# Kernel tuning notes

Measured on AMD Instinct MI355X. Metric: run time of the kernel, lower is better.

## Reference

```python
import jax, jax.numpy as jnp
from jax import lax

D_MODEL = 2048
BATCH = 1
SEQ = 16384
DEPTH = 4
DEC_BATCH = 32
DEC_SEQ = 64
PAST_LEN = 4096

CHUNK = 64
N_MIXERS = 3
N_A = (DEPTH + 2) // 3
N_B = (DEPTH + 1) // 3
N_C = DEPTH // 3
NORM_EPS = 1e-5
D_FF = 4 * D_MODEL

ATTN_HEADS = 32
ATTN_KV_HEADS = 4
ATTN_GROUP = ATTN_HEADS // ATTN_KV_HEADS
HEAD_DIM = D_MODEL // ATTN_HEADS
WINDOW = 128
WINDOW_CHUNKS = WINDOW // CHUNK
ROT_DIM = HEAD_DIM // 4
ROPE_THETA = 500000.0
QKV_DIM = (ATTN_HEADS + 2 * ATTN_KV_HEADS) * HEAD_DIM

RET_HEADS = 8
RET_DK = D_MODEL // RET_HEADS
RET_DV = 2 * RET_DK
RET_THETA = 10000.0
RET_GN_EPS = 1e-5
RET_IN_DIM = 2 * RET_HEADS * RET_DK + 2 * RET_HEADS * RET_DV

RWKV_HS = 64
RWKV_HEADS = D_MODEL // RWKV_HS
DECAY_LORA = 96
AAA_LORA = 96
GATE_LORA = 256
RWKV_GN_EPS = 64e-5


f32 = jnp.float32


def rmsnorm(x, g):
    xf = x.astype(f32)
    y = xf * lax.rsqrt(jnp.mean(xf * xf, axis=-1, keepdims=True) + NORM_EPS)
    return (y * g).astype(x.dtype)


def rope(x, pos, rot_dim, theta):
    half = rot_dim // 2
    inv = theta ** (-jnp.arange(half, dtype=f32) / half)
    ang = pos.astype(f32)[:, None] * inv[None, :]
    cos = jnp.cos(ang)[:, None, :]
    sin = jnp.sin(ang)[:, None, :]
    xf = x.astype(f32)
    x1, x2 = xf[..., :half], xf[..., half:rot_dim]
    out = jnp.concatenate([x1 * cos - x2 * sin, x2 * cos + x1 * sin, xf[..., rot_dim:]], axis=-1)
    return out.astype(x.dtype)


def sq_relu_mlp(h, w_up, w_down):
    return jnp.square(jax.nn.relu(h @ w_up)) @ w_down


def attn_qkv(h, w_qkv, pos):
    B, T, _ = h.shape
    qkv = h @ w_qkv
    qd, kd = ATTN_HEADS * HEAD_DIM, ATTN_KV_HEADS * HEAD_DIM
    q = qkv[..., :qd].reshape(B, T, ATTN_HEADS, HEAD_DIM)
    k = qkv[..., qd:qd + kd].reshape(B, T, ATTN_KV_HEADS, HEAD_DIM)
    v = qkv[..., qd + kd:].reshape(B, T, ATTN_KV_HEADS, HEAD_DIM)
    return rope(q, pos, ROT_DIM, ROPE_THETA), rope(k, pos, ROT_DIM, ROPE_THETA), v


def sink_attend(q, k, v, sinks, mask):
    s = jnp.einsum('bnqkgd,bnskd->bnkgqs', q, k).astype(f32) * (HEAD_DIM ** -0.5)
    if mask is not None:
        s = jnp.where(mask, s, -jnp.inf)
    sink = jnp.broadcast_to(sinks.astype(f32).reshape(ATTN_KV_HEADS, ATTN_GROUP, 1, 1), s.shape[:-1] + (1,))
    p = jax.nn.softmax(jnp.concatenate([s, sink], axis=-1), axis=-1)[..., :-1]
    return jnp.einsum('bnkgqs,bnskd->bnqkgd', p.astype(v.dtype), v)


def attn_prompt(h, w_qkv, sinks, w_o):
    B, T, _ = h.shape
    nc = T // CHUNK
    q, k, v = attn_qkv(h, w_qkv, jnp.arange(T))
    qc = q.reshape(B, nc, CHUNK, ATTN_KV_HEADS, ATTN_GROUP, HEAD_DIM)

    def band(x):
        xp = jnp.concatenate([jnp.zeros((B, WINDOW, ATTN_KV_HEADS, HEAD_DIM), x.dtype), x], axis=1)
        xp = xp.reshape(B, nc + WINDOW_CHUNKS, CHUNK, ATTN_KV_HEADS, HEAD_DIM)
        return jnp.concatenate([xp[:, j:j + nc] for j in range(WINDOW_CHUNKS + 1)], axis=2)

    kb, vb = band(k), band(v)
    key_chunk = jnp.arange(nc)[:, None] + jnp.arange((WINDOW_CHUNKS + 1) * CHUNK)[None, :] // CHUNK - WINDOW_CHUNKS
    mask = (key_chunk >= 0)[None, :, None, None, None, :]
    o = sink_attend(qc, kb, vb, sinks, mask).reshape(B, T, ATTN_HEADS * HEAD_DIM)
    return o @ w_o, k[:, -WINDOW:], v[:, -WINDOW:]


def attn_sample(h, cache_k, cache_v, w_qkv, sinks, w_o):
    B, T, _ = h.shape
    q, k, v = attn_qkv(h, w_qkv, PAST_LEN + jnp.arange(T))
    k_all = jnp.concatenate([cache_k.astype(k.dtype), k], axis=1)
    v_all = jnp.concatenate([cache_v.astype(v.dtype), v], axis=1)
    qc = q.reshape(B, 1, T, ATTN_KV_HEADS, ATTN_GROUP, HEAD_DIM)
    o = sink_attend(qc, k_all[:, None], v_all[:, None], sinks, None).reshape(B, T, ATTN_HEADS * HEAD_DIM)
    return o @ w_o, k_all[:, -WINDOW:], v_all[:, -WINDOW:]


def ret_project(h, w_in, pos):
    B, T, _ = h.shape
    proj = h @ w_in
    qd, vd = RET_HEADS * RET_DK, RET_HEADS * RET_DV
    q = proj[..., :qd].reshape(B, T, RET_HEADS, RET_DK)
    k = proj[..., qd:2 * qd].reshape(B, T, RET_HEADS, RET_DK)
    v = proj[..., 2 * qd:2 * qd + vd].reshape(B, T, RET_HEADS, RET_DV)
    g = proj[..., 2 * qd + vd:]
    q = rope(q, pos, RET_DK, RET_THETA)
    k = rope(k, pos, RET_DK, RET_THETA) * (RET_DK ** -0.5)
    return q, k, v, g


def retention_chunk(S, q, k, v):
    L = q.shape[1]
    lg = jnp.log1p(-jnp.exp2(-5.0 - jnp.arange(RET_HEADS, dtype=f32)))
    idx = jnp.arange(L, dtype=f32)
    diff = idx[:, None] - idx[None, :]
    decay = jnp.where(diff >= 0, jnp.exp(lg[:, None, None] * jnp.maximum(diff, 0.0)[None]), 0.0)
    qf, kf, vf = q.astype(f32), k.astype(f32), v.astype(f32)
    scores = jnp.einsum('blhd,bmhd->bhlm', qf, kf) * decay[None]
    xi = jnp.exp(lg[None, :] * (idx + 1.0)[:, None])
    zeta = jnp.exp(lg[None, :] * (L - 1.0 - idx)[:, None])
    o = jnp.einsum('bhlm,bmhe->blhe', scores, vf) + jnp.einsum('blhd,bhde->blhe', qf * xi[None, :, :, None], S)
    S_new = jnp.exp(lg * L)[None, :, None, None] * S + jnp.einsum('blhd,blhe->bhde', kf * zeta[None, :, :, None], vf)
    return S_new, o


def ret_output(o, g, gn_w, w_o):
    B, T = o.shape[:2]
    mu = jnp.mean(o, axis=-1, keepdims=True)
    var = jnp.mean(jnp.square(o - mu), axis=-1, keepdims=True)
    on = ((o - mu) * lax.rsqrt(var + RET_GN_EPS)).reshape(B, T, RET_HEADS * RET_DV) * gn_w
    return (jax.nn.silu(g.astype(f32)) * on).astype(g.dtype) @ w_o


def retention_prompt(h, w_in, gn_w, w_o):
    B, T, _ = h.shape
    nc = T // CHUNK
    q, k, v, g = ret_project(h, w_in, jnp.arange(T))
    to_chunks = lambda x: jnp.moveaxis(x.reshape((B, nc, CHUNK) + x.shape[2:]), 1, 0)
    S0 = jnp.zeros((B, RET_HEADS, RET_DK, RET_DV), f32)
    S, o = lax.scan(lambda s, qkv: retention_chunk(s, *qkv), S0, (to_chunks(q), to_chunks(k), to_chunks(v)))
    o = jnp.moveaxis(o, 0, 1).reshape(B, T, RET_HEADS, RET_DV)
    return ret_output(o, g, gn_w, w_o), S.astype(h.dtype)


def retention_sample(h, S_prev, w_in, gn_w, w_o):
    T = h.shape[1]
    q, k, v, g = ret_project(h, w_in, PAST_LEN + jnp.arange(T))
    S, o = retention_chunk(S_prev.astype(f32), q, k, v)
    return ret_output(o, g, gn_w, w_o), S.astype(S_prev.dtype)


def rwkv_mix(h, shift_prev, S0, mu, w_rkv, w_o, w0, w1, w2, a0, a1, a2, g1, g2, k_k, k_a, r_k, ln_w, ln_b):
    B, T, D = h.shape
    x_prev = jnp.concatenate([shift_prev[:, None].astype(h.dtype), h[:, :-1]], axis=1)
    xx = x_prev - h
    lerp = lambda i: h + xx * mu[i]
    r = lerp(0) @ w_rkv[0]
    k = lerp(2) @ w_rkv[1]
    v = lerp(3) @ w_rkv[2]
    w_log = -jax.nn.softplus(-(w0 + jnp.tanh(lerp(1) @ w1) @ w2).astype(f32)) - 0.5
    a = jax.nn.sigmoid((a0 + (lerp(4) @ a1) @ a2).astype(f32))
    g = jax.nn.sigmoid(lerp(5) @ g1) @ g2
    heads = lambda x: x.astype(f32).reshape(B, T, RWKV_HEADS, RWKV_HS)
    per_head = lambda p: p.astype(f32).reshape(RWKV_HEADS, RWKV_HS)
    r, k, v, a = heads(r), heads(k), heads(v), heads(a)
    decay = jnp.exp(-jnp.exp(heads(w_log)))
    kk = k * per_head(k_k)
    kk = kk / jnp.maximum(jnp.sqrt(jnp.sum(kk * kk, axis=-1, keepdims=True)), 1e-12)
    k = k * (1.0 + (a - 1.0) * per_head(k_a))

    def step(S, inp):
        r_t, k_t, v_t, w_t, kk_t, a_t = inp
        S = (S * w_t[:, :, None, :]
             + jnp.einsum('bhvk,bhk->bhv', S, -kk_t)[..., None] * (kk_t * a_t)[:, :, None, :]
             + v_t[..., None] * k_t[:, :, None, :])
        return S, jnp.einsum('bhvk,bhk->bhv', S, r_t)

    xs = tuple(jnp.moveaxis(t, 1, 0) for t in (r, k, v, decay, kk, a))
    S, o = lax.scan(step, S0.astype(f32), xs)
    o = jnp.moveaxis(o, 0, 1)
    mu_o = jnp.mean(o, axis=-1, keepdims=True)
    var_o = jnp.mean(jnp.square(o - mu_o), axis=-1, keepdims=True)
    on = ((o - mu_o) * lax.rsqrt(var_o + RWKV_GN_EPS)).reshape(B, T, D) * ln_w + ln_b
    bonus = (jnp.sum(r * k * r_k.astype(f32), axis=-1, keepdims=True) * v).reshape(B, T, D)
    out = ((on + bonus) * g.astype(f32)).astype(h.dtype) @ w_o
    return out, h[:, -1], S.astype(S0.dtype)


def setup_inputs(seed: int = 0) -> dict:
    key = jax.random.key(seed)
    ks = iter(jax.random.split(key, 48))

    def nrm(shape, scale):
        return jax.random.normal(next(ks), shape, f32) * scale

    def gain(shape):
        return 1.0 + nrm(shape, 0.02)

    D = D_MODEL
    return {
        'x_prompt': nrm((BATCH, SEQ, D), 1.0),
        'x_sample': nrm((DEC_BATCH, DEC_SEQ, D), 1.0),
        'cache_attn_k': nrm((N_A, DEC_BATCH, WINDOW, ATTN_KV_HEADS, HEAD_DIM), 1.0),
        'cache_attn_v': nrm((N_A, DEC_BATCH, WINDOW, ATTN_KV_HEADS, HEAD_DIM), 1.0),
        'state_ret': nrm((N_B, DEC_BATCH, RET_HEADS, RET_DK, RET_DV), 1.0),
        'state_rwkv': nrm((N_C, DEC_BATCH, RWKV_HEADS, RWKV_HS, RWKV_HS), 0.2),
        'state_rwkv_shift': nrm((N_C, DEC_BATCH, D), 1.0),
        'norm_mix': gain((DEPTH, D)),
        'norm_mlp': gain((DEPTH, D)),
        'norm_final': gain((D,)),
        'attn_w_qkv': nrm((N_A, D, QKV_DIM), D ** -0.5),
        'attn_sinks': nrm((N_A, ATTN_HEADS), 1.0),
        'attn_w_o': nrm((N_A, ATTN_HEADS * HEAD_DIM, D), (ATTN_HEADS * HEAD_DIM) ** -0.5),
        'ret_w_in': nrm((N_B, D, RET_IN_DIM), D ** -0.5),
        'ret_gn_w': gain((N_B, RET_HEADS * RET_DV)),
        'ret_w_o': nrm((N_B, RET_HEADS * RET_DV, D), (RET_HEADS * RET_DV) ** -0.5),
        'rwkv_mu': jax.random.uniform(next(ks), (N_C, 6, D), f32),
        'rwkv_w_rkv': nrm((N_C, 3, D, D), D ** -0.5),
        'rwkv_w_o': nrm((N_C, D, D), D ** -0.5),
        'rwkv_w0': -2.0 + nrm((N_C, D), 0.5),
        'rwkv_w1': nrm((N_C, D, DECAY_LORA), D ** -0.5),
        'rwkv_w2': nrm((N_C, DECAY_LORA, D), 0.5 * DECAY_LORA ** -0.5),
        'rwkv_a0': nrm((N_C, D), 0.1),
# ... rest of the reference not shown
```

## Files before the change

kernel.hip:

```cpp
#include <hip/hip_runtime.h>
#include <cstdio>
#include <cstdint>

#ifndef MK_PER_PHASE
#define MK_PER_PHASE 0
#endif

#define GAS __attribute__((address_space(1)))
#define LAS __attribute__((address_space(3)))
#define DI __device__ __forceinline__
typedef unsigned short bf16_t;
typedef short bf16x8 __attribute__((ext_vector_type(8)));
typedef short s16x4 __attribute__((ext_vector_type(4)));
typedef float f32x2 __attribute__((ext_vector_type(2)));
typedef float f32x4 __attribute__((ext_vector_type(4)));
typedef float f32x16 __attribute__((ext_vector_type(16)));
typedef unsigned u32x2 __attribute__((ext_vector_type(2)));
typedef unsigned u32x4 __attribute__((ext_vector_type(4)));
typedef __bf16 bf16x2_t __attribute__((ext_vector_type(2)));
typedef GAS unsigned gu32;

DI unsigned pk2(float lo, float hi) { f32x2 v = {lo, hi}; bf16x2_t b = __builtin_convertvector(v, bf16x2_t); return __builtin_bit_cast(unsigned, b); }
DI float bf2f(unsigned short u) { return __builtin_bit_cast(float, (unsigned)u << 16); }
DI float bflo(unsigned u) { return __builtin_bit_cast(float, u << 16); }
// ... 427 lines not shown
    unsigned* bar; unsigned x;
    volatile LAS unsigned* st;
};

__device__ __forceinline__ XcdBarrier xcd_barrier_post(unsigned* bar, volatile LAS unsigned* st, int wave_id) {
    XcdBarrier b; b.bar = bar; b.x = xb_xcc_id(); b.st = st;
    if (wave_id == 0 && lane_now() == 0) (void)xb_add(&bar[XB_XCNT(b.x)], 1u);
    return b;
}
__device__ __forceinline__ void xcd_barrier_complete(unsigned* bar, unsigned x, unsigned& nloc, unsigned& nx) {
    const unsigned G = gridDim.x * gridDim.y * gridDim.z;
    unsigned sum, cnt, mine, sp = 0u;
    for (;;) {
        sum = 0u; cnt = 0u; mine = 0u;
#pragma unroll
        for (unsigned j = 0; j < 16; ++j) { const unsigned c = xb_ld(&bar[XB_XCNT(j)]); sum += c; cnt += (c > 0u) ? 1u : 0u; mine = (j == x) ? c : mine; }
        if (sum == G) break;
        __builtin_amdgcn_s_sleep(1);
        if ((++sp & 255u) == 0u) { if (xb_ld(&bar[XB_TMO])) break; if (sp > XB_SPIN_CAP) { atomicAdd(&bar[XB_TMO], 1u); break; } }
    }
    nloc = mine > 0u ? mine : 1u; nx = cnt > 0u ? cnt : 1u;
}

__device__ __forceinline__ void xcd_barrier(const XcdBarrier& b, int wave_id) {
    asm volatile("s_waitcnt vmcnt(0)" ::: "memory");
    __syncthreads();
    if (wave_id == 0 && lane_now() == 0) {
        unsigned* bar = b.bar;
        __builtin_amdgcn_s_waitcnt(0);
        unsigned nloc = b.st[0], nx = b.st[1];
        if (nloc == 0u) { xcd_barrier_complete(bar, b.x, nloc, nx); b.st[0] = nloc; b.st[1] = nx; }
        const unsigned old = xb_add(&bar[XB_XSUB(b.x)], 1u);
        const unsigned gen = old / nloc;
        if (old + 1u == (gen + 1u) * nloc) {
            __builtin_amdgcn_fence(__ATOMIC_RELEASE, "agent");
            asm volatile("s_waitcnt vmcnt(0)" ::: "memory");
            const unsigned og = xb_add(&bar[XB_TOP], 1u);
            const unsigned tg = og / nx;
            if (og + 1u == (tg + 1u) * nx) xb_add(&bar[XB_TOPGEN], 1u);
            else XB_SPIN(xb_ld(&bar[XB_TOPGEN]) == tg, bar);
            __builtin_amdgcn_fence(__ATOMIC_ACQUIRE, "agent");
            xb_add(&bar[XB_XGEN(b.x)], 1u);
            asm volatile("s_waitcnt vmcnt(0)" ::: "memory");
        } else {
            XB_SPIN(xb_ld(&bar[XB_XGEN(b.x)]) == gen, bar);
            __builtin_amdgcn_fence(__ATOMIC_ACQUIRE, "agent");
            asm volatile("s_waitcnt vmcnt(0)" ::: "memory");
        }
    }
    __syncthreads();
}
struct WG { LAS unsigned char* lds; int tid, lane, wave, gw, ngw, G, bid; };

DI void convert_w(const WG& w, const float* W, int Kv, int Nv, bf16_t* WT, int Kp, int Np, const float* gain = nullptr, int b0 = 0, int nb = 0) {
    const int nkt = Kp / 128, nnt = Np / 128, ntile = nkt * nnt; if (nb == 0) nb = w.G;
    if (w.bid < b0) return;
    int tile = w.bid - b0; if (tile >= ntile) return;
    int tid = w.tid; asm volatile("" : "+v"(tid)); const int lane = tid & 63, wv = tid >> 6;
    f32x4 r0[8], r1[8], r2[8], r3[8]; float g0[8], g1[8], g2[8], g3[8]; int it = 0;
#define CW_LOAD(dst, gd, tl) { const int k0_ = ((tl) / nnt) * 128, n0_ = ((tl) % nnt) * 128; _Pragma("unroll") for (int i = 0; i < 8; ++i) { const int k = k0_ + 16 * wv + 2 * i + (lane >> 5), n = n0_ + 4 * (lane & 31); \
        f32x4 x_ = (f32x4){0.f, 0.f, 0.f, 0.f}; float g_ = 1.f; if (k < Kv && n < Nv) { x_ = *(const f32x4*)(W + (size_t)k * Nv + n); if (gain) g_ = gain[k]; } dst[i] = x_; gd[i] = g_; } }
#define CW_STEP(cur, gc, pf, gp) { const int k0 = (tile / nnt) * 128, n0 = (tile % nnt) * 128; LAS float* T = (LAS float*)w.lds + (it & 1) * (128 * 129 + 64); const int tp_ = tile + 3 * nb; \
        if (tp_ < ntile) CW_LOAD(pf, gp, tp_) \
        _Pragma("unroll") for (int i = 0; i < 8; ++i) { const int kk = 16 * wv + 2 * i + (lane >> 5); LAS float* tp = T + kk * 129 + 4 * (lane & 31); tp[0] = cur[i].x * gc[i]; tp[1] = cur[i].y * gc[i]; tp[2] = cur[i].z * gc[i]; tp[3] = cur[i].w * gc[i]; } \
        LDS_BARRIER(); \
        _Pragma("unroll") for (int i = 0; i < 4; ++i) { const int nn = 16 * wv + 4 * i + (lane >> 4), kj = 8 * (lane & 15); const LAS float* sp = T + kj * 129 + nn; \
            u32x4 o; o.x = pk2(sp[0], sp[129]); o.y = pk2(sp[2 * 129], sp[3 * 129]); o.z = pk2(sp[4 * 129], sp[5 * 129]); o.w = pk2(sp[6 * 129], sp[7 * 129]); \
            *(u32x4*)(WT + (size_t)(n0 + nn) * Kp + k0 + kj) = o; } \
        ++it; tile += nb; }
    CW_LOAD(r0, g0, tile)
    if (tile + nb < ntile) CW_LOAD(r1, g1, tile + nb)
    if (tile + 2 * nb < ntile) CW_LOAD(r2, g2, tile + 2 * nb)
    LDS_BARRIER();
    for (;;) {
        CW_STEP(r0, g0, r3, g3) if (tile >= ntile) break;
        CW_STEP(r1, g1, r0, g0) if (tile >= ntile) break;
        CW_STEP(r2, g2, r1, g1) if (tile >= ntile) break;
        CW_STEP(r3, g3, r2, g2) if (tile >= ntile) break;
    }
#undef CW_LOAD
#undef CW_STEP
    LDS_BARRIER();
}

DI void rows0(const WG& w, const float* xp, const float* xs, bf16_t* XB, float* SS) {
    for (int m = w.gw; m < M; m += w.ngw) {
        const float* xr = (m < MP) ? xp + (size_t)m * DM : xs + (size_t)(m - MP) * DM;
        f32x4 v[8]; float s = 0.f;
#pragma unroll
        for (int j = 0; j < 8; ++j) { v[j] = ((const f32x4*)xr)[w.lane + 64 * j]; s += (v[j].x * v[j].x + v[j].y * v[j].y) + (v[j].z * v[j].z + v[j].w * v[j].w); }
        s = wave_sum_fast(s); if (w.lane < 32) SS[(size_t)m * 32 + w.lane] = (w.lane == 0) ? s : 0.f;
#pragma unroll
        for (int j = 0; j < 8; ++j) { u32x2 o; o.x = pk2(v[j].x, v[j].y); o.y = pk2(v[j].z, v[j].w); ((u32x2*)(XB + (size_t)m * DM))[w.lane + 64 * j] = o; }
    }
}
DI float rs_of_row(const float* ps, int m, int lane) { const float v = (lane < 32) ? ps[(size_t)m * 32 + lane] : 0.f; return 1.f / sqrtf(wave_sum_fast(v) * (1.f / DM) + NORM_EPS); }
DI void norm_rows(const WG& w, const float* xp, const float* xs, const float* gain, bf16_t* H, float* shp, float* shs) {
    for (int m = w.gw; m < M; m += w.ngw) {
        const float* xr = (m < MP) ? xp + (size_t)m * DM : xs + (size_t)(m - MP) * DM;
        f32x4 v[8]; float s = 0.f;
#pragma unroll
        for (int j = 0; j < 8; ++j) { v[j] = ((const f32x4*)xr)[w.lane + 64 * j]; s += (v[j].x * v[j].x + v[j].y * v[j].y) + (v[j].z * v[j].z + v[j].w * v[j].w); }
        const float rs = 1.f / sqrtf(wave_sum_fast(s) * (1.f / DM) + NORM_EPS);
        float* sh = nullptr;
        if (shp && m == MP - 1) sh = shp; else if (shs && m >= MP && (m & 63) == 63) sh = shs + (size_t)((m - MP) >> 6) * DM;
#pragma unroll
        for (int j = 0; j < 8; ++j) { const f32x4 g = ((const f32x4*)gain)[w.lane + 64 * j]; const f32x4 y = v[j] * rs * g;
            u32x2 o; o.x = pk2(y.x, y.y); o.y = pk2(y.z, y.w); ((u32x2*)(H + (size_t)m * DM))[w.lane + 64 * j] = o;
            if (sh) ((f32x4*)sh)[w.lane + 64 * j] = y; }
    }
// ... 696 lines not shown
    constexpr int RPW = FIN_RPW, NRG = M / RPW, NE = FIN_RG_A + (NRG - FIN_RG_B), NL = FIN_RG_B - FIN_RG_A;
    for (int task = gw; task < 4 * (EARLY ? NE : NL); task += ngw) { const int cq = task & 3, ix = task >> 2, rg = EARLY ? (ix < FIN_RG_A ? ix : ix - FIN_RG_A + FIN_RG_B) : ix + FIN_RG_A, m0 = rg * RPW, c0 = 512 * cq + 8 * w.lane, hd = c0 >> 6;
        const f32x4 w0 = *(const f32x4*)(in.ln_w + c0), w1 = *(const f32x4*)(in.ln_w + c0 + 4), b0 = *(const f32x4*)(in.ln_b + c0), b1 = *(const f32x4*)(in.ln_b + c0 + 4);
        const float lw8[8] = {w0.x, w0.y, w0.z, w0.w, w1.x, w1.y, w1.z, w1.w}, lb8[8] = {b0.x, b0.y, b0.z, b0.w, b1.x, b1.y, b1.z, b1.w};
#pragma unroll 4
        for (int rr = 0; rr < RPW; ++rr) { const int m = m0 + rr; const size_t off = (size_t)m * DM + c0;
            const u32x4 ov = *(const u32x4*)(in.Ob + off), vv = *(const u32x4*)(in.Vb + off), gv = *(const u32x4*)(in.Gb + off);
            const float bon = in.bonus[(size_t)m * WH + hd];
            float o[8] = {bflo(ov.x), bfhi(ov.x), bflo(ov.y), bfhi(ov.y), bflo(ov.z), bfhi(ov.z), bflo(ov.w), bfhi(ov.w)};
            const float vf[8] = {bflo(vv.x), bfhi(vv.x), bflo(vv.y), bfhi(vv.y), bflo(vv.z), bfhi(vv.z), bflo(vv.w), bfhi(vv.w)};
            const float gf[8] = {bflo(gv.x), bfhi(gv.x), bflo(gv.y), bfhi(gv.y), bflo(gv.z), bfhi(gv.z), bflo(gv.w), bfhi(gv.w)};
            float s1 = 0.f;
#pragma unroll
            for (int e = 0; e < 8; ++e) s1 += o[e];
            const float mean = sum8_dpp(s1) * (1.f / 64.f); float s2 = 0.f;
#pragma unroll
            for (int e = 0; e < 8; ++e) { o[e] -= mean; s2 += o[e] * o[e]; }
            const float rs = 1.f / sqrtf(sum8_dpp(s2) * (1.f / 64.f) + 64e-5f);
#pragma unroll
            for (int e = 0; e < 8; ++e) o[e] = (o[e] * rs * lw8[e] + lb8[e] + bon * vf[e]) * gf[e];
            u32x4 r; r.x = pk2(o[0], o[1]); r.y = pk2(o[2], o[3]); r.z = pk2(o[4], o[5]); r.w = pk2(o[6], o[7]); *(u32x4*)(Odst + off) = r; }
    }
}
DI void rwkv_phi(const WG& w, const RwkvIn& in, int k, unsigned char* seg0, unsigned char* seg1, unsigned char* sbuf, const float* st_in, float* outP, float* outS, int dup, gu32* qctr, volatile LAS unsigned* qw) {
    if (k >= 1 && w.bid < 64) {
        const int sg = k - 1, hd = w.bid >> 1, vh = w.bid & 1; const unsigned char* sb = (sg & 1) ? seg1 : seg0; float* st = outP + (size_t)hd * 4096;
        rwkv_scan_prompt(w, sb + (size_t)hd * REC, (size_t)WH * REC, WSEG, hd, vh, 64 * WSEG * sg, sg == 0 ? nullptr : st, st, in.Ob, dup);
    }
    {
        const int nseg = (k < WNSEG) ? WSEG * WH : 0, nsmp = (k == 1 || k == 2) ? 512 : 0, lo = (k - 1) * 512, ntot = nseg + nsmp;
        unsigned char* sb = (k & 1) ? seg1 : seg0;
#define PAIR_OF(q, cvar, hvar, rvar) { if ((q) < nseg) { cvar = WSEG * k + ((q) >> 5); hvar = (q) & 31; rvar = sb + (size_t)(q) * REC; } else { const int p_ = lo + (q) - nseg; cvar = NCHP + (p_ >> 5); hvar = p_ & 31; rvar = sbuf + (size_t)p_ * REC; } }
#define Q_FETCH(var) { if (w.tid == 0) qw[0] = __hip_atomic_fetch_add(qctr, 1u, __ATOMIC_RELAXED, __HIP_MEMORY_SCOPE_AGENT); LDS_BARRIER(); var = (int)qw[0]; LDS_BARRIER(); }
        if (ntot > 0) {
            PrepRaw cur, nxt; int q, qn; Q_FETCH(q) Q_FETCH(qn)
            if (q < ntot) { int c0, h0; unsigned char* r0; PAIR_OF(q, c0, h0, r0) (void)r0; prep_load(w, in, c0, h0, cur); }
#pragma unroll 1
            while (q < ntot) { int cc_, hh_; unsigned char* rr_; PAIR_OF(q, cc_, hh_, rr_)
                if (qn < ntot) { int c1, h1; unsigned char* r1; PAIR_OF(qn, c1, h1, r1) (void)r1; prep_load(w, in, c1, h1, nxt); }
                rwkv_prep_pair(w, in, cc_, hh_, rr_, cur, qctr, qw);
                const int q2 = (int)qw[0];
                cur = nxt; q = qn; qn = q2; }
        }
#undef Q_FETCH
#undef PAIR_OF
    }
    if (k == 3) { const int nb = w.G, b0 = w.bid;
        for (int id = b0 * 8 + w.wave; id < DBATCH * WH * 2; id += nb * 8) { const int p = id >> 1, vh = id & 1, b = p >> 5, hd = p & 31;
            rwkv_scan_task(w.lane, sbuf + (size_t)p * REC, 0, 1, hd, vh, MP + 64 * b, st_in + (size_t)p * 4096, outS + (size_t)p * 4096, in.Ob, dup); } }
    if (k == WNSEG && w.bid >= 64 && !dup) rwkv_final_phase<true>(w, in, in.Ob, (w.bid - 64) * 8 + w.wave, (w.G - 64) * 8);
}
constexpr size_t MiB = (size_t)1 << 20;
constexpr size_t WS_CTL = 0, CTL_ZERO_BYTES = 1 * MiB;
constexpr size_t WS_WUP = 1 * MiB, WS_WDN = 33 * MiB, WS_WMIX = 65 * MiB, WS_H = 129 * MiB, WS_BIG = 201 * MiB, WS_SS = WS_BIG + 777 * MiB, WS_END = WS_SS + 23 * MiB;
constexpr size_t U72 = 72 * MiB;
constexpr int CW_BAR = 4096, CW_QUEUE = 16384, CW_SPLIT = 65536;
constexpr int LDS_BYTES = 163840, LDSCTL_OFF = LDS_BYTES - 512, MISC_OFF = LDSCTL_OFF + 320;
constexpr int NPHASE = 36;

constexpr size_t O_Y = 0, O_KP = (size_t)M * DM, O_VP = O_KP + 65536, O_KS = O_VP + 65536, O_VS = O_KS + 2097152, O_RP = O_VS + 2097152, O_RS = O_RP + 1048576,
                 O_WP = O_RS + 33554432, O_WS = O_WP + 131072, O_SHP = O_WS + 4194304, O_SHS = O_SHP + 2048, O_END = O_SHS + 65536;

struct Args { const float* in[34]; float* out; unsigned char* ws; int ph_lo, ph_hi, dup, pad; };

DI void up_convert(const WG& w, const Args& a, int layer, int b0, int nb) { convert_w(w, a.in[32] + (size_t)layer * DM * DFF, DM, DFF, (bf16_t*)(a.ws + WS_WUP), DM, DFF, a.in[8] + (size_t)layer * DM, b0, nb); }
DI void dn_convert(const WG& w, const Args& a, int layer, int b0, int nb) { convert_w(w, a.in[33] + (size_t)layer * DFF * DM, DFF, DM, (bf16_t*)(a.ws + WS_WDN), DFF, DM, nullptr, b0, nb); }
DI void attn_convert(const WG& w, const Args& a, int j, int layer, int b0, int nb) {
    convert_w(w, a.in[10] + (size_t)j * DM * AQKV, DM, AQKV, (bf16_t*)(a.ws + WS_WMIX), DM, AQKV, a.in[7] + (size_t)layer * DM, b0, nb);
    convert_w(w, a.in[12] + (size_t)j * DM * DM, DM, DM, (bf16_t*)(a.ws + WS_WMIX + 10 * MiB), DM, DM, nullptr, b0, nb);
}
DI void ret_convert(const WG& w, const Args& a, int b0, int nb) {
    convert_w(w, a.in[13], DM, RIN, (bf16_t*)(a.ws + WS_WMIX), DM, RIN, a.in[7] + 1 * DM, b0, nb); convert_w(w, a.in[15], RVD, DM, (bf16_t*)(a.ws + WS_WMIX + 48 * MiB), RVD, DM, nullptr, b0, nb);
}
DI void rwkv_convert(const WG& w, const Args& a, int b0, int nb) {
    unsigned char* WMIX = a.ws + WS_WMIX;
#pragma unroll 1
    for (int z = 0; z < 3; ++z) convert_w(w, a.in[17] + (size_t)z * DM * DM, DM, DM, (bf16_t*)(WMIX + (size_t)z * 8 * MiB), DM, DM, nullptr, b0, nb);
    convert_w(w, a.in[18], DM, DM, (bf16_t*)(WMIX + 24 * MiB), DM, DM, nullptr, b0, nb);
    convert_w(w, a.in[20], DM, 96, (bf16_t*)(WMIX + 32 * MiB), DM, 256, nullptr, b0, nb); convert_w(w, a.in[23], DM, 96, (bf16_t*)(WMIX + 33 * MiB), DM, 256, nullptr, b0, nb); convert_w(w, a.in[25], DM, 256, (bf16_t*)(WMIX + 34 * MiB), DM, 256, nullptr, b0, nb);
    convert_w(w, a.in[21], 96, DM, (bf16_t*)(WMIX + 35 * MiB), 256, DM, nullptr, b0, nb); convert_w(w, a.in[24], 96, DM, (bf16_t*)(WMIX + 36 * MiB), 256, DM, nullptr, b0, nb); convert_w(w, a.in[26], 256, DM, (bf16_t*)(WMIX + 37 * MiB), 256, DM, nullptr, b0, nb);
}

__global__ void __launch_bounds__(512, 2) fwd_kernel(Args args) {
    extern __shared__ __attribute__((aligned(16))) unsigned char lds_raw[];
    WG w; w.lds = (LAS unsigned char*)lds_raw; w.tid = threadIdx.x; w.lane = w.tid & 63; w.wave = __builtin_amdgcn_readfirstlane(w.tid >> 6);
    w.G = gridDim.x; w.bid = blockIdx.x; w.gw = w.bid * 8 + w.wave; w.ngw = w.G * 8;
    volatile LAS unsigned* MISC = (volatile LAS unsigned*)(w.lds + MISC_OFF);
    for (int u = w.tid; u < (LDS_BYTES - LDSCTL_OFF) / 4; u += 512) ((LAS unsigned*)(w.lds + LDSCTL_OFF))[u] = 0u;
    __syncthreads();
    unsigned char* ws = args.ws; gu32* ctl = (gu32*)(ws + WS_CTL);
    XcdBarrier bar; bar.bar = (unsigned*)(ctl + CW_BAR); bar.x = 0; bar.st = nullptr;
#if !MK_PER_PHASE
    bar = xcd_barrier_post((unsigned*)(ctl + CW_BAR), MISC + 8, w.wave);
#endif
    const int lo = args.ph_lo, hi = args.ph_hi;
    bf16_t* XBO = args.dup ? (bf16_t*)(ws + WS_BIG + 432 * MiB) : (bf16_t*)(ws + WS_H); const size_t ssd = args.dup ? ((WS_BIG + 504 * MiB) - WS_SS) / 4 : 0;
    bf16_t* XB = (bf16_t*)(ws + WS_H);
    float* SS = (float*)(ws + WS_SS);
    bf16_t* WUP = (bf16_t*)(ws + WS_WUP); bf16_t* WDN = (bf16_t*)(ws + WS_WDN); unsigned char* WMIX = ws + WS_WMIX; unsigned char* BIG = ws + WS_BIG;
    const float* norm_mix = args.in[7];
    int ph = 0;
#if MK_PER_PHASE
#define SEAM() do { } while (0)
#else
#define SEAM() xcd_barrier(bar, w.wave)
#endif
#define PH_BEGIN if (ph >= lo && ph < hi) { { const int l_ = lane_now(); w.lane = l_; w.tid = w.wave * 64 + l_; }
#define PH_END   if (ph + 1 < hi) SEAM(); } ++ph;
#define GEMM_LDS ((PG8_LAS unsigned char*)w.lds)
#define SSQ(s) (SS + (size_t)(s) * M * 32)
#define RSTAB ((const LAS float*)(w.lds + pg8::RSTAB_OFF))
#define SK_SLAB ((float*)(BIG + 300 * MiB))
#define SK_CNT ((unsigned*)(ctl + CW_SPLIT + (size_t)(ph * 16 + (args.dup & 15)) * 256))
#define SK_SETUP if (w.tid == 0) { volatile LAS unsigned long long* skp_ = (volatile LAS unsigned long long*)(w.lds + pg8::SK_LDS_OFF); skp_[0] = (unsigned long long)SK_SLAB; }
#define GEMM_RESID_SK(Aexpr, Wexpr, Kdim, ssq_, nsl_) { pg8::Gemm g{Aexpr, Wexpr, M, DM, Kdim, 0, 0}; pg8::Order S; S.init_full_rounds(M, DM, w.G, w.bid); pg8::EpiResid E{nullptr, nullptr, XBO, ssq_}; pg8::gemm_phase<pg8::EpiResid>(GEMM_LDS, g, S, E, w.wave); \
        pg8::OrderSK S2; S2.init(M, DM, w.G, w.bid, nsl_); pg8::Unit u2; if (!(args.dup & 32) && S2.next(0, u2, (Kdim) / 64)) { SK_SETUP const int st_ = w.bid % (w.G >> 2), ks_ = w.bid / (w.G >> 2); pg8::EpiSlab E2{(const LAS unsigned*)(w.lds + pg8::SK_LDS_OFF), st_ * 4 + ks_}; \
            pg8::gemm_phase<pg8::EpiSlab, true, true, true, pg8::OrderSK>(GEMM_LDS, g, S2, E2, w.wave); pg8::sk_reduce(w.lds, SK_SLAB, SK_CNT, u2, st_, ks_, nsl_, XBO, ssq_, w.wave); } }
#define TAIL_SK 192
#define TAIL_B0 64
#define MLP_PHASES(s_in, nsl_, tail_stmt) \
    PH_BEGIN { pg8::Gemm g{XB, WUP, M, DFF, DM, 0, 0}; pg8::Order S; S.init(M, DFF, 1, w.G, w.bid); pg8::fill_rs_table(w.lds, S, SSQ(s_in), w.tid); pg8::EpiRelu2 E{(bf16_t*)BIG, DFF, RSTAB}; pg8::gemm_phase<pg8::EpiRelu2>(GEMM_LDS, g, S, E, w.wave); } PH_END \
    PH_BEGIN { GEMM_RESID_SK((bf16_t*)BIG, WDN, DFF, SSQ((s_in) + 1) + ssd, nsl_) if (!(args.dup & 16)) { tail_stmt } } PH_END
#define ATTN_PHASES(j, resP_, resS_, s_in, tail_stmt) { \
    bf16_t* Qb = (bf16_t*)BIG; bf16_t* Kb = (bf16_t*)(BIG + 72 * MiB); bf16_t* Vb = (bf16_t*)(BIG + 81 * MiB); bf16_t* AO = (bf16_t*)(BIG + 90 * MiB); \
    const float* ck = args.in[2] + (size_t)(j) * 1048576; const float* cv = args.in[3] + (size_t)(j) * 1048576; \
    float* kS = args.out + O_KS + (size_t)(j) * 1048576; float* vS = args.out + O_VS + (size_t)(j) * 1048576; \
    PH_BEGIN { pg8::Gemm g{XB, (bf16_t*)WMIX, M, AQKV, DM, 0, 0}; pg8::Order S; S.init(M, AQKV, 1, w.G, w.bid); pg8::fill_rs_table(w.lds, S, SSQ(s_in), w.tid); pg8::EpiAttnQKV E{Qb, args.out, O_KP + (size_t)(j) * 32768, O_KS + (size_t)(j) * 1048576, RSTAB}; pg8::gemm_phase<pg8::EpiAttnQKV>(GEMM_LDS, g, S, E, w.wave); } PH_END \
    PH_BEGIN attn_phase(w, Qb, Kb, Vb, ck, cv, args.in[11] + (j) * AH, AO); cache_shift(w, ck, cv, kS, vS); PH_END \
    PH_BEGIN { pg8::Gemm g{AO, (bf16_t*)(WMIX + 10 * MiB), M, DM, DM, 0, 0}; pg8::Order S; S.init(M, DM, 1, w.G, w.bid); pg8::EpiResid E{resP_, resS_, XBO, SSQ((s_in) + 1) + ssd}; pg8::gemm_phase<pg8::EpiResid>(GEMM_LDS, g, S, E, w.wave); tail_stmt } PH_END }

    PH_BEGIN rows0(w, args.in[0], args.in[1], XB, SSQ(0)); attn_convert(w, args, 0, 0, 0, 0); up_convert(w, args, 0, 0, 0); PH_END
    ATTN_PHASES(0, args.in[0], args.in[1], 0, dn_convert(w, args, 0, TAIL_B0, w.G - TAIL_B0);)
    MLP_PHASES(1, 3, ret_convert(w, args, TAIL_SK, w.G - TAIL_SK); up_convert(w, args, 1, TAIL_SK, w.G - TAIL_SK);)
    {
        bf16_t* P = (bf16_t*)BIG; bf16_t* RO = (bf16_t*)(BIG + 432 * MiB);
        PH_BEGIN { pg8::Gemm g{XB, (bf16_t*)WMIX, M, RIN, DM, 0, 0}; pg8::Order S; S.init(M, RIN, 1, w.G, w.bid); pg8::fill_rs_table(w.lds, S, SSQ(2), w.tid); pg8::EpiRetProj E{P, RSTAB}; pg8::gemm_phase<pg8::EpiRetProj>(GEMM_LDS, g, S, E, w.wave); } PH_END
        bf16_t* slots = (bf16_t*)(BIG + 576 * MiB);
        PH_BEGIN ret_chain_phase<0>(w, P, RO, args.in[4], slots, args.out + O_RS, 0); PH_END
        PH_BEGIN ret_prefix_phase(w, slots, args.out + O_RP); PH_END
        PH_BEGIN ret_chain_phase<1>(w, P, RO, args.in[4], slots, args.out + O_RS, args.dup); PH_END
        PH_BEGIN ret_gn_phase(w, P, RO, args.in[14], args.dup ? (bf16_t*)(BIG + 576 * MiB) : RO); PH_END
        PH_BEGIN { GEMM_RESID_SK(RO, (bf16_t*)(WMIX + 48 * MiB), RVD, SSQ(3) + ssd, 3) dn_convert(w, args, 1, TAIL_SK, w.G - TAIL_SK); } PH_END
    }
    MLP_PHASES(3, 3, rwkv_convert(w, args, TAIL_SK, w.G - TAIL_SK); up_convert(w, args, 2, TAIL_SK, w.G - TAIL_SK);)
    {
        bf16_t* XL = (bf16_t*)BIG; bf16_t* Rb = (bf16_t*)(BIG + 432 * MiB); bf16_t* L1 = (bf16_t*)(BIG + 648 * MiB);
        float* LW = (float*)BIG; bf16_t* Ab = (bf16_t*)(BIG + 144 * MiB); bf16_t* Gb = (bf16_t*)(BIG + 216 * MiB);
        unsigned char* seg0 = BIG + 288 * MiB; unsigned char* seg1 = BIG + 345 * MiB; float* bonus = (float*)(BIG + 402 * MiB); unsigned char* sbuf = BIG + 648 * MiB;
        bf16_t* Ob = (bf16_t*)(BIG + 705 * MiB);
        RwkvIn rin{Rb, Rb + (size_t)M * DM, Rb + (size_t)2 * M * DM, Ab, Gb, LW, args.in[27], args.in[28], args.in[29], args.in[30], args.in[31], bonus, Ob};
        PH_BEGIN lerp_rows(w, XB, SSQ(4), norm_mix + 2 * DM, args.in[6], args.in[16], XL, args.out + O_SHP, args.out + O_SHS); PH_END
        PH_BEGIN { { pg8::Gemm g{XL, (bf16_t*)WMIX, M, DM, DM, U72, 8 * MiB}; pg8::Order S; S.init(M, DM, 3, w.G, w.bid); pg8::EpiAct E{Rb, DM, (size_t)M * DM, 0, (const LAS float*)nullptr}; pg8::gemm_phase<pg8::EpiAct>(GEMM_LDS, g, S, E, w.wave); }
                   { pg8::Gemm g{XL + (size_t)3 * M * DM, (bf16_t*)(WMIX + 32 * MiB), M, 256, DM, U72, 1 * MiB}; pg8::Order S; S.init(M, 256, 3, w.G, w.bid); pg8::EpiAct E{L1, 256, (size_t)M * 256, 2 | (0 << 4) | (3 << 8), (const LAS float*)nullptr}; pg8::gemm_phase<pg8::EpiAct>(GEMM_LDS, g, S, E, w.wave); } } PH_END
        PH_BEGIN { int k2 = 256; asm volatile("" : "+s"(k2));     pg8::Gemm g{L1, (bf16_t*)(WMIX + 35 * MiB), M, DM, k2, (size_t)M * 256 * 2, 1 * MiB}; pg8::Order S; S.init(M, DM, 3, w.G, w.bid); pg8::EpiRwkv2 E{LW, Ab, args.in[19], args.in[22]}; pg8::gemm_phase<pg8::EpiRwkv2>(GEMM_LDS, g, S, E, w.wave); } PH_END
#pragma unroll 1
        for (int k = 0; k < 9; ++k) { PH_BEGIN rwkv_phi(w, rin, k, seg0, seg1, sbuf, args.in[5], args.out + O_WP, args.out + O_WS, args.dup, ctl + CW_QUEUE + 64 * (k + 16 * (args.dup & 15)), MISC + 16); PH_END }
        PH_BEGIN rwkv_final_phase<false>(w, rin, args.dup ? (bf16_t*)(BIG + 576 * MiB) : Ob, w.gw, w.ngw); PH_END
        PH_BEGIN { pg8::Gemm g{Ob, (bf16_t*)(WMIX + 24 * MiB), M, DM, DM, 0, 0}; pg8::Order S; S.init(M, DM, 1, w.G, w.bid); pg8::EpiResid E{nullptr, nullptr, XBO, SSQ(5) + ssd}; pg8::gemm_phase<pg8::EpiResid>(GEMM_LDS, g, S, E, w.wave); dn_convert(w, args, 2, TAIL_B0, w.G - TAIL_B0); } PH_END
    }
    MLP_PHASES(5, 3, attn_convert(w, args, 1, 3, TAIL_SK, w.G - TAIL_SK); up_convert(w, args, 3, TAIL_SK, w.G - TAIL_SK);)
    ATTN_PHASES(1, (const float*)nullptr, (const float*)nullptr, 6, dn_convert(w, args, 3, TAIL_B0, w.G - TAIL_B0);)
    PH_BEGIN { pg8::Gemm g{XB, WUP, M, DFF, DM, 0, 0}; pg8::Order S; S.init(M, DFF, 1, w.G, w.bid); pg8::fill_rs_table(w.lds, S, SSQ(7), w.tid); pg8::EpiRelu2 E{(bf16_t*)BIG, DFF, RSTAB}; pg8::gemm_phase<pg8::EpiRelu2>(GEMM_LDS, g, S, E, w.wave); } PH_END
    PH_BEGIN { GEMM_RESID_SK((bf16_t*)BIG, WDN, DFF, SSQ(8) + ssd, 4) } PH_END
    PH_BEGIN final_norm(w, XB, SSQ(8), args.in[9], args.out); PH_END
}

extern "C" void kernel_launch(void* const* d_in, const int* in_sizes, int n_in, void* d_out, int out_size, void* d_ws, size_t ws_size, hipStream_t stream) {
    static int grid = 0;
    if (grid == 0) {
        if (n_in != 34 || (size_t)out_size != O_END || ws_size < WS_END) { fprintf(stderr, "kernel_launch: unexpected shapes: n_in %d out %d ws %zu (need %zu)\n", n_in, out_size, ws_size, (size_t)WS_END); grid = -1; return; }
        int dev = 0, cus = 0;
        if (hipGetDevice(&dev) != hipSuccess || hipDeviceGetAttribute(&cus, hipDeviceAttributeMultiprocessorCount, dev) != hipSuccess) { grid = -1; return; }
        if (hipFuncSetAttribute((const void*)fwd_kernel, hipFuncAttributeMaxDynamicSharedMemorySize, LDS_BYTES) != hipSuccess) { fprintf(stderr, "kernel_launch: hipFuncSetAttribute failed\n"); grid = -1; return; }
        int per_cu = 0;
        if (hipOccupancyMaxActiveBlocksPerMultiprocessor(&per_cu, (const void*)fwd_kernel, 512, LDS_BYTES) != hipSuccess || per_cu < 1) { fprintf(stderr, "kernel_launch: occupancy query reports %d\n", per_cu); }
        (void)hipGetLastError();
        grid = cus;
    }
    if (grid < 0) return;
    (void)hipMemsetAsync((char*)d_ws + WS_CTL, 0, CTL_ZERO_BYTES, stream);
    Args a{};
    for (int i = 0; i < 34; ++i) a.in[i] = (const float*)d_in[i];
    a.out = (float*)d_out; a.ws = (unsigned char*)d_ws;
#if MK_PER_PHASE
    static const unsigned char REP[NPHASE] = { 1 };
    for (int p = 0; p < NPHASE; ++p) for (int r = 0; r < REP[p]; ++r) { a.ph_lo = p; a.ph_hi = p + 1; a.dup = (r == 0) ? 0 : 1; hipLaunchKernelGGL(fwd_kernel, dim3(grid), dim3(512), LDS_BYTES, stream, a); }
#else
    a.ph_lo = 0; a.ph_hi = NPHASE;
    hipLaunchKernelGGL(fwd_kernel, dim3(grid), dim3(512), LDS_BYTES, stream, a);
#endif
}
```

Before: 8.926 ms.

## Double-buffer MLP up-projection weights to rebalance conversion tail work across phases

```diff
diff --git a/kernel.hip b/kernel.hip
--- a/kernel.hip
+++ b/kernel.hip
@@ -503,10 +503,11 @@
 }
 struct WG { LAS unsigned char* lds; int tid, lane, wave, gw, ngw, G, bid; };
 
-DI void convert_w(const WG& w, const float* W, int Kv, int Nv, bf16_t* WT, int Kp, int Np, const float* gain = nullptr, int b0 = 0, int nb = 0) {
-    const int nkt = Kp / 128, nnt = Np / 128, ntile = nkt * nnt; if (nb == 0) nb = w.G;
-    if (w.bid < b0) return;
-    int tile = w.bid - b0; if (tile >= ntile) return;
+DI void convert_w(const WG& w, const float* W, int Kv, int Nv, bf16_t* WT, int Kp, int Np, const float* gain = nullptr, int b0 = 0, int nb = 0, int part = 0) {
+    const int nkt = Kp / 128, nnt = Np / 128, nall = nkt * nnt; if (nb == 0) nb = w.G;
+    if (w.bid < b0 || w.bid >= b0 + nb) return;
+    const int tcut = (nall * 5) >> 3, ntile = (part == 1) ? tcut : nall;
+    int tile = ((part == 2) ? tcut : 0) + (w.bid - b0); if (tile >= ntile) return;
     int tid = w.tid; asm volatile("" : "+v"(tid)); const int lane = tid & 63, wv = tid >> 6;
     f32x4 r0[8], r1[8], r2[8], r3[8]; float g0[8], g1[8], g2[8], g3[8]; int it = 0;
 #define CW_LOAD(dst, gd, tl) { const int k0_ = ((tl) / nnt) * 128, n0_ = ((tl) % nnt) * 128; _Pragma("unroll") for (int i = 0; i < 8; ++i) { const int k = k0_ + 16 * wv + 2 * i + (lane >> 5), n = n0_ + 4 * (lane & 31); \
@@ -1309,7 +1310,7 @@
 }
 constexpr size_t MiB = (size_t)1 << 20;
 constexpr size_t WS_CTL = 0, CTL_ZERO_BYTES = 1 * MiB;
-constexpr size_t WS_WUP = 1 * MiB, WS_WDN = 33 * MiB, WS_WMIX = 65 * MiB, WS_H = 129 * MiB, WS_BIG = 201 * MiB, WS_SS = WS_BIG + 777 * MiB, WS_END = WS_SS + 23 * MiB;
+constexpr size_t WS_WUP = 1 * MiB, WS_WDN = 33 * MiB, WS_WMIX = 65 * MiB, WS_H = 129 * MiB, WS_BIG = 201 * MiB, WS_SS = WS_BIG + 777 * MiB, WS_WUP2 = WS_SS + 23 * MiB, WS_END = WS_WUP2 + 32 * MiB;
 constexpr size_t U72 = 72 * MiB;
 constexpr int CW_BAR = 4096, CW_QUEUE = 16384, CW_SPLIT = 65536;
 constexpr int LDS_BYTES = 163840, LDSCTL_OFF = LDS_BYTES - 512, MISC_OFF = LDSCTL_OFF + 320;
@@ -1320,22 +1321,22 @@
 
 struct Args { const float* in[34]; float* out; unsigned char* ws; int ph_lo, ph_hi, dup, pad; };
 
-DI void up_convert(const WG& w, const Args& a, int layer, int b0, int nb) { convert_w(w, a.in[32] + (size_t)layer * DM * DFF, DM, DFF, (bf16_t*)(a.ws + WS_WUP), DM, DFF, a.in[8] + (size_t)layer * DM, b0, nb); }
-DI void dn_convert(const WG& w, const Args& a, int layer, int b0, int nb) { convert_w(w, a.in[33] + (size_t)layer * DFF * DM, DFF, DM, (bf16_t*)(a.ws + WS_WDN), DFF, DM, nullptr, b0, nb); }
-DI void attn_convert(const WG& w, const Args& a, int j, int layer, int b0, int nb) {
-    convert_w(w, a.in[10] + (size_t)j * DM * AQKV, DM, AQKV, (bf16_t*)(a.ws + WS_WMIX), DM, AQKV, a.in[7] + (size_t)layer * DM, b0, nb);
-    convert_w(w, a.in[12] + (size_t)j * DM * DM, DM, DM, (bf16_t*)(a.ws + WS_WMIX + 10 * MiB), DM, DM, nullptr, b0, nb);
-}
-DI void ret_convert(const WG& w, const Args& a, int b0, int nb) {
-    convert_w(w, a.in[13], DM, RIN, (bf16_t*)(a.ws + WS_WMIX), DM, RIN, a.in[7] + 1 * DM, b0, nb); convert_w(w, a.in[15], RVD, DM, (bf16_t*)(a.ws + WS_WMIX + 48 * MiB), RVD, DM, nullptr, b0, nb);
-}
-DI void rwkv_convert(const WG& w, const Args& a, int b0, int nb) {
+DI void up_convert(const WG& w, const Args& a, int layer, int b0, int nb, int part = 0) { convert_w(w, a.in[32] + (size_t)layer * DM * DFF, DM, DFF, (bf16_t*)(a.ws + ((layer & 1) ? WS_WUP2 : WS_WUP)), DM, DFF, a.in[8] + (size_t)layer * DM, b0, nb, part); }
+DI void dn_convert(const WG& w, const Args& a, int layer, int b0, int nb, int part = 0) { convert_w(w, a.in[33] + (size_t)layer * DFF * DM, DFF, DM, (bf16_t*)(a.ws + WS_WDN), DFF, DM, nullptr, b0, nb, part); }
+DI void attn_convert(const WG& w, const Args& a, int j, int layer, int b0, int nb, int part = 0) {
+    convert_w(w, a.in[10] + (size_t)j * DM * AQKV, DM, AQKV, (bf16_t*)(a.ws + WS_WMIX), DM, AQKV, a.in[7] + (size_t)layer * DM, b0, nb, part);
+    convert_w(w, a.in[12] + (size_t)j * DM * DM, DM, DM, (bf16_t*)(a.ws + WS_WMIX + 10 * MiB), DM, DM, nullptr, b0, nb, part);
+}
+DI void ret_convert(const WG& w, const Args& a, int b0, int nb, int part = 0) {
+    convert_w(w, a.in[13], DM, RIN, (bf16_t*)(a.ws + WS_WMIX), DM, RIN, a.in[7] + 1 * DM, b0, nb, part); convert_w(w, a.in[15], RVD, DM, (bf16_t*)(a.ws + WS_WMIX + 48 * MiB), RVD, DM, nullptr, b0, nb, part);
+}
+DI void rwkv_convert(const WG& w, const Args& a, int b0, int nb, int part = 0) {
     unsigned char* WMIX = a.ws + WS_WMIX;
 #pragma unroll 1
-    for (int z = 0; z < 3; ++z) convert_w(w, a.in[17] + (size_t)z * DM * DM, DM, DM, (bf16_t*)(WMIX + (size_t)z * 8 * MiB), DM, DM, nullptr, b0, nb);
-    convert_w(w, a.in[18], DM, DM, (bf16_t*)(WMIX + 24 * MiB), DM, DM, nullptr, b0, nb);
-    convert_w(w, a.in[20], DM, 96, (bf16_t*)(WMIX + 32 * MiB), DM, 256, nullptr, b0, nb); convert_w(w, a.in[23], DM, 96, (bf16_t*)(WMIX + 33 * MiB), DM, 256, nullptr, b0, nb); convert_w(w, a.in[25], DM, 256, (bf16_t*)(WMIX + 34 * MiB), DM, 256, nullptr, b0, nb);
-    convert_w(w, a.in[21], 96, DM, (bf16_t*)(WMIX + 35 * MiB), 256, DM, nullptr, b0, nb); convert_w(w, a.in[24], 96, DM, (bf16_t*)(WMIX + 36 * MiB), 256, DM, nullptr, b0, nb); convert_w(w, a.in[26], 256, DM, (bf16_t*)(WMIX + 37 * MiB), 256, DM, nullptr, b0, nb);
+    for (int z = 0; z < 3; ++z) convert_w(w, a.in[17] + (size_t)z * DM * DM, DM, DM, (bf16_t*)(WMIX + (size_t)z * 8 * MiB), DM, DM, nullptr, b0, nb, part);
+    convert_w(w, a.in[18], DM, DM, (bf16_t*)(WMIX + 24 * MiB), DM, DM, nullptr, b0, nb, part);
+    convert_w(w, a.in[20], DM, 96, (bf16_t*)(WMIX + 32 * MiB), DM, 256, nullptr, b0, nb, part); convert_w(w, a.in[23], DM, 96, (bf16_t*)(WMIX + 33 * MiB), DM, 256, nullptr, b0, nb, part); convert_w(w, a.in[25], DM, 256, (bf16_t*)(WMIX + 34 * MiB), DM, 256, nullptr, b0, nb, part);
+    convert_w(w, a.in[21], 96, DM, (bf16_t*)(WMIX + 35 * MiB), 256, DM, nullptr, b0, nb, part); convert_w(w, a.in[24], 96, DM, (bf16_t*)(WMIX + 36 * MiB), 256, DM, nullptr, b0, nb, part); convert_w(w, a.in[26], 256, DM, (bf16_t*)(WMIX + 37 * MiB), 256, DM, nullptr, b0, nb, part);
 }
 
 __global__ void __launch_bounds__(512, 2) fwd_kernel(Args args) {
@@ -1354,7 +1355,7 @@
     bf16_t* XBO = args.dup ? (bf16_t*)(ws + WS_BIG + 432 * MiB) : (bf16_t*)(ws + WS_H); const size_t ssd = args.dup ? ((WS_BIG + 504 * MiB) - WS_SS) / 4 : 0;
     bf16_t* XB = (bf16_t*)(ws + WS_H);
     float* SS = (float*)(ws + WS_SS);
-    bf16_t* WUP = (bf16_t*)(ws + WS_WUP); bf16_t* WDN = (bf16_t*)(ws + WS_WDN); unsigned char* WMIX = ws + WS_WMIX; unsigned char* BIG = ws + WS_BIG;
+    bf16_t* WUP = (bf16_t*)(ws + WS_WUP); bf16_t* WUP2 = (bf16_t*)(ws + WS_WUP2); bf16_t* WDN = (bf16_t*)(ws + WS_WDN); unsigned char* WMIX = ws + WS_WMIX; unsigned char* BIG = ws + WS_BIG;
     const float* norm_mix = args.in[7];
     int ph = 0;
 #if MK_PER_PHASE
@@ -1375,8 +1376,8 @@
             pg8::gemm_phase<pg8::EpiSlab, true, true, true, pg8::OrderSK>(GEMM_LDS, g, S2, E2, w.wave); pg8::sk_reduce(w.lds, SK_SLAB, SK_CNT, u2, st_, ks_, nsl_, XBO, ssq_, w.wave); } }
 #define TAIL_SK 192
 #define TAIL_B0 64
-#define MLP_PHASES(s_in, nsl_, tail_stmt) \
-    PH_BEGIN { pg8::Gemm g{XB, WUP, M, DFF, DM, 0, 0}; pg8::Order S; S.init(M, DFF, 1, w.G, w.bid); pg8::fill_rs_table(w.lds, S, SSQ(s_in), w.tid); pg8::EpiRelu2 E{(bf16_t*)BIG, DFF, RSTAB}; pg8::gemm_phase<pg8::EpiRelu2>(GEMM_LDS, g, S, E, w.wave); } PH_END \
+#define MLP_PHASES(s_in, nsl_, wup_, tail_stmt) \
+    PH_BEGIN { pg8::Gemm g{XB, wup_, M, DFF, DM, 0, 0}; pg8::Order S; S.init(M, DFF, 1, w.G, w.bid); pg8::fill_rs_table(w.lds, S, SSQ(s_in), w.tid); pg8::EpiRelu2 E{(bf16_t*)BIG, DFF, RSTAB}; pg8::gemm_phase<pg8::EpiRelu2>(GEMM_LDS, g, S, E, w.wave); } PH_END \
     PH_BEGIN { GEMM_RESID_SK((bf16_t*)BIG, WDN, DFF, SSQ((s_in) + 1) + ssd, nsl_) if (!(args.dup & 16)) { tail_stmt } } PH_END
 #define ATTN_PHASES(j, resP_, resS_, s_in, tail_stmt) { \
     bf16_t* Qb = (bf16_t*)BIG; bf16_t* Kb = (bf16_t*)(BIG + 72 * MiB); bf16_t* Vb = (bf16_t*)(BIG + 81 * MiB); bf16_t* AO = (bf16_t*)(BIG + 90 * MiB); \
@@ -1387,8 +1388,8 @@
     PH_BEGIN { pg8::Gemm g{AO, (bf16_t*)(WMIX + 10 * MiB), M, DM, DM, 0, 0}; pg8::Order S; S.init(M, DM, 1, w.G, w.bid); pg8::EpiResid E{resP_, resS_, XBO, SSQ((s_in) + 1) + ssd}; pg8::gemm_phase<pg8::EpiResid>(GEMM_LDS, g, S, E, w.wave); tail_stmt } PH_END }
 
     PH_BEGIN rows0(w, args.in[0], args.in[1], XB, SSQ(0)); attn_convert(w, args, 0, 0, 0, 0); up_convert(w, args, 0, 0, 0); PH_END
-    ATTN_PHASES(0, args.in[0], args.in[1], 0, dn_convert(w, args, 0, TAIL_B0, w.G - TAIL_B0);)
-    MLP_PHASES(1, 3, ret_convert(w, args, TAIL_SK, w.G - TAIL_SK); up_convert(w, args, 1, TAIL_SK, w.G - TAIL_SK);)
+    ATTN_PHASES(0, args.in[0], args.in[1], 0, dn_convert(w, args, 0, TAIL_B0, w.G - TAIL_B0); up_convert(w, args, 1, TAIL_B0, w.G - TAIL_B0);)
+    MLP_PHASES(1, 3, WUP, ret_convert(w, args, TAIL_SK, w.G - TAIL_SK);)
     {
         bf16_t* P = (bf16_t*)BIG; bf16_t* RO = (bf16_t*)(BIG + 432 * MiB);
         PH_BEGIN { pg8::Gemm g{XB, (bf16_t*)WMIX, M, RIN, DM, 0, 0}; pg8::Order S; S.init(M, RIN, 1, w.G, w.bid); pg8::fill_rs_table(w.lds, S, SSQ(2), w.tid); pg8::EpiRetProj E{P, RSTAB}; pg8::gemm_phase<pg8::EpiRetProj>(GEMM_LDS, g, S, E, w.wave); } PH_END
@@ -1399,7 +1400,7 @@
         PH_BEGIN ret_gn_phase(w, P, RO, args.in[14], args.dup ? (bf16_t*)(BIG + 576 * MiB) : RO); PH_END
         PH_BEGIN { GEMM_RESID_SK(RO, (bf16_t*)(WMIX + 48 * MiB), RVD, SSQ(3) + ssd, 3) dn_convert(w, args, 1, TAIL_SK, w.G - TAIL_SK); } PH_END
     }
-    MLP_PHASES(3, 3, rwkv_convert(w, args, TAIL_SK, w.G - TAIL_SK); up_convert(w, args, 2, TAIL_SK, w.G - TAIL_SK);)
+    MLP_PHASES(3, 3, WUP2, rwkv_convert(w, args, TAIL_SK, w.G - TAIL_SK); up_convert(w, args, 2, TAIL_SK, w.G - TAIL_SK);)
     {
         bf16_t* XL = (bf16_t*)BIG; bf16_t* Rb = (bf16_t*)(BIG + 432 * MiB); bf16_t* L1 = (bf16_t*)(BIG + 648 * MiB);
         float* LW = (float*)BIG; bf16_t* Ab = (bf16_t*)(BIG + 144 * MiB); bf16_t* Gb = (bf16_t*)(BIG + 216 * MiB);
@@ -1413,12 +1414,12 @@
 #pragma unroll 1
         for (int k = 0; k < 9; ++k) { PH_BEGIN rwkv_phi(w, rin, k, seg0, seg1, sbuf, args.in[5], args.out + O_WP, args.out + O_WS, args.dup, ctl + CW_QUEUE + 64 * (k + 16 * (args.dup & 15)), MISC + 16); PH_END }
         PH_BEGIN rwkv_final_phase<false>(w, rin, args.dup ? (bf16_t*)(BIG + 576 * MiB) : Ob, w.gw, w.ngw); PH_END
-        PH_BEGIN { pg8::Gemm g{Ob, (bf16_t*)(WMIX + 24 * MiB), M, DM, DM, 0, 0}; pg8::Order S; S.init(M, DM, 1, w.G, w.bid); pg8::EpiResid E{nullptr, nullptr, XBO, SSQ(5) + ssd}; pg8::gemm_phase<pg8::EpiResid>(GEMM_LDS, g, S, E, w.wave); dn_convert(w, args, 2, TAIL_B0, w.G - TAIL_B0); } PH_END
-    }
-    MLP_PHASES(5, 3, attn_convert(w, args, 1, 3, TAIL_SK, w.G - TAIL_SK); up_convert(w, args, 3, TAIL_SK, w.G - TAIL_SK);)
+        PH_BEGIN { pg8::Gemm g{Ob, (bf16_t*)(WMIX + 24 * MiB), M, DM, DM, 0, 0}; pg8::Order S; S.init(M, DM, 1, w.G, w.bid); pg8::EpiResid E{nullptr, nullptr, XBO, SSQ(5) + ssd}; pg8::gemm_phase<pg8::EpiResid>(GEMM_LDS, g, S, E, w.wave); dn_convert(w, args, 2, TAIL_B0, w.G - TAIL_B0); up_convert(w, args, 3, TAIL_B0, w.G - TAIL_B0); } PH_END
+    }
+    MLP_PHASES(5, 3, WUP, attn_convert(w, args, 1, 3, TAIL_SK, w.G - TAIL_SK);)
     ATTN_PHASES(1, (const float*)nullptr, (const float*)nullptr, 6, dn_convert(w, args, 3, TAIL_B0, w.G - TAIL_B0);)
-    PH_BEGIN { pg8::Gemm g{XB, WUP, M, DFF, DM, 0, 0}; pg8::Order S; S.init(M, DFF, 1, w.G, w.bid); pg8::fill_rs_table(w.lds, S, SSQ(7), w.tid); pg8::EpiRelu2 E{(bf16_t*)BIG, DFF, RSTAB}; pg8::gemm_phase<pg8::EpiRelu2>(GEMM_LDS, g, S, E, w.wave); } PH_END
-    PH_BEGIN { GEMM_RESID_SK((bf16_t*)BIG, WDN, DFF, SSQ(8) + ssd, 4) } PH_END
+    PH_BEGIN { pg8::Gemm g{XB, WUP2, M, DFF, DM, 0, 0}; pg8::Order S; S.init(M, DFF, 1, w.G, w.bid); pg8::fill_rs_table(w.lds, S, SSQ(7), w.tid); pg8::EpiRelu2 E{(bf16_t*)BIG, DFF, RSTAB}; pg8::gemm_phase<pg8::EpiRelu2>(GEMM_LDS, g, S, E, w.wave); } PH_END
+    PH_BEGIN { GEMM_RESID_SK((bf16_t*)BIG, WDN, DFF, SSQ(8) + ssd, 3) } PH_END
     PH_BEGIN final_norm(w, XB, SSQ(8), args.in[9], args.out); PH_END
 }
 
```

After: 8.916 ms. No clear change (-0.1%).
